# Kernel optimization log

Measured on AMD Instinct MI355X. Metric: run time of the kernel, lower is better.

## Reference

```python
import math
import jax, jax.numpy as jnp
from jax import lax
import numpy as np

D_MODEL = 1024
BATCH = 32
SEQ = 2048
DEPTH = 1
DEC_BATCH = 8
DEC_SEQ = 16
PAST_LEN = 4096

CHUNK = 64
D_FF = 2816
SSD_EXPAND = 2
D_INNER = SSD_EXPAND * D_MODEL
SSD_HEAD_DIM = 64
SSD_HEADS = D_INNER // SSD_HEAD_DIM
SSD_GROUPS = 8
SSD_HPG = SSD_HEADS // SSD_GROUPS
SSD_STATE = 128
CONV_K = 4
CONV_DIM = D_INNER + 2 * SSD_GROUPS * SSD_STATE
POOL_WINDOWS = (2, 4, 8, 16)
POOL_GROUPS = 4
D_POOL = D_MODEL
POOL_GROUP_DIM = D_POOL // POOL_GROUPS
POOL_BUF = max(POOL_WINDOWS) - 1
N_BRANCHES = 2
D_IN_PROJ = D_INNER + CONV_DIM + SSD_HEADS + D_POOL + N_BRANCHES * D_MODEL
EPS = 1e-6


def _rms_norm(x, g):
    xf = x.astype(jnp.float32)
    y = xf * lax.rsqrt(jnp.mean(xf * xf, axis=-1, keepdims=True) + EPS)
    return (y * g.astype(jnp.float32)).astype(x.dtype)


def _grouped_rms_norm(x, g):
    b, t, _ = x.shape
    xf = x.astype(jnp.float32).reshape(b, t, SSD_GROUPS, D_INNER // SSD_GROUPS)
    y = xf * lax.rsqrt(jnp.mean(xf * xf, axis=-1, keepdims=True) + EPS)
    return (y.reshape(b, t, D_INNER) * g.astype(jnp.float32)).astype(x.dtype)


def _swiglu(x, w_gate, w_up, w_down):
    return (jax.nn.silu(x @ w_gate) * (x @ w_up)) @ w_down


def _causal_dwconv(x, buf, w, b):
    t = x.shape[1]
    xp = jnp.concatenate([buf.astype(x.dtype), x], axis=1)
    out = b.astype(x.dtype)
    for k in range(CONV_K):
        out = out + xp[:, k:k + t] * w[k]
    return out, xp[:, -(CONV_K - 1):]


def _ssd_scan(xh, dt, a, bm, cm, h0):
    b, t = xh.shape[0], xh.shape[1]
    blk = min(CHUNK, t)
    nc = t // blk
    xg = xh.reshape(b, nc, blk, SSD_GROUPS, SSD_HPG, SSD_HEAD_DIM)
    dtg = dt.reshape(b, nc, blk, SSD_GROUPS, SSD_HPG)
    bc = bm.reshape(b, nc, blk, SSD_GROUPS, SSD_STATE)
    cc = cm.reshape(b, nc, blk, SSD_GROUPS, SSD_STATE)
    a_cs = jnp.cumsum(dtg * a.reshape(SSD_GROUPS, SSD_HPG), axis=2)
    xdt = xg * dtg[..., None]
    seg = a_cs[:, :, :, None] - a_cs[:, :, None, :]
    causal = jnp.tril(jnp.ones((blk, blk), dtype=bool))[:, :, None, None]
    decay = jnp.exp(jnp.where(causal, seg, -jnp.inf))
    scores = jnp.einsum('bclgn,bcsgn->bclsg', cc, bc)
    y_diag = jnp.einsum('bclsg,bclsgh,bcsghp->bclghp', scores, decay, xdt)
    decay_to_end = jnp.exp(a_cs[:, :, -1:] - a_cs)
    blk_states = jnp.einsum('bclgn,bclgh,bclghp->bcghpn', bc, decay_to_end, xdt)
    blk_decay = jnp.exp(a_cs[:, :, -1])

    def step(h, inp):
        st, dec = inp
        return dec[..., None, None] * h + st, h

    h0g = h0.reshape(b, SSD_GROUPS, SSD_HPG, SSD_HEAD_DIM, SSD_STATE)
    h_fin, h_prev = lax.scan(step, h0g, (jnp.moveaxis(blk_states, 1, 0), jnp.moveaxis(blk_decay, 1, 0)))
    h_prev = jnp.moveaxis(h_prev, 0, 1)
    y_off = jnp.einsum('bclgn,bclgh,bcghpn->bclghp', cc, jnp.exp(a_cs), h_prev)
    y = (y_diag + y_off).reshape(b, t, SSD_HEADS, SSD_HEAD_DIM)
    return y, h_fin.reshape(b, SSD_HEADS, SSD_HEAD_DIM, SSD_STATE)


def _multiscale_pool(u, buf, pos0):
    t = u.shape[1]
    up = jnp.concatenate([buf.astype(u.dtype), u], axis=1)
    cs = jnp.cumsum(up.astype(jnp.float32), axis=1)
    cs = jnp.pad(cs, ((0, 0), (1, 0), (0, 0)))
    pos = pos0 + jnp.arange(t, dtype=jnp.int32)
    outs = []
    for gi, k in enumerate(POOL_WINDOWS):
        sl = slice(gi * POOL_GROUP_DIM, (gi + 1) * POOL_GROUP_DIM)
        lo = POOL_BUF + 1 - k
        wsum = cs[:, POOL_BUF + 1:POOL_BUF + 1 + t, sl] - cs[:, lo:lo + t, sl]
        cnt = jnp.minimum(pos + 1, k).astype(jnp.float32)[None, :, None]
        outs.append(wsum / cnt)
    pooled = jnp.concatenate(outs, axis=-1).astype(u.dtype) - u
    return pooled, up[:, -POOL_BUF:]


def _mixer(h, conv_buf, ssm_state, pool_buf, pos0, p):
    b, t, _ = h.shape
    proj = h @ p['w_in']
    cuts = np.cumsum([D_INNER, CONV_DIM, SSD_HEADS, D_POOL, D_MODEL]).tolist()
    z, xbc, dt_raw, u_pool, g_a, g_b = jnp.split(proj, cuts, axis=-1)
    xbc, new_conv = _causal_dwconv(xbc, conv_buf, p['conv_w'], p['conv_b'])
    xbc = jax.nn.silu(xbc)
    xs, bm, cm = jnp.split(xbc, [D_INNER, D_INNER + SSD_GROUPS * SSD_STATE], axis=-1)
    xh = xs.reshape(b, t, SSD_HEADS, SSD_HEAD_DIM).astype(jnp.float32)
    dt = jax.nn.softplus(dt_raw.astype(jnp.float32) + p['dt_bias'].astype(jnp.float32))
    a = -jnp.exp(p['a_log'].astype(jnp.float32))
    y, new_ssm = _ssd_scan(xh, dt, a,
                           bm.reshape(b, t, SSD_GROUPS, SSD_STATE).astype(jnp.float32),
                           cm.reshape(b, t, SSD_GROUPS, SSD_STATE).astype(jnp.float32),
                           ssm_state.astype(jnp.float32))
    y = y + p['d_skip'].astype(jnp.float32)[:, None] * xh
    y = y.reshape(b, t, D_INNER).astype(h.dtype) * jax.nn.silu(z)
    y_a = _grouped_rms_norm(y, p['ssd_norm_g']) @ p['w_proj_ssd']
    pooled, new_pool = _multiscale_pool(u_pool, pool_buf, pos0)
    mixed = jnp.einsum('btgc,gcd->btgd', pooled.reshape(b, t, POOL_GROUPS, POOL_GROUP_DIM), p['pool_mix'])
    y_b = (mixed.reshape(b, t, D_POOL) * p['pool_scale']) @ p['w_proj_pool']
    gate_a = jax.nn.sigmoid(g_a.astype(jnp.float32)).astype(h.dtype)
    gate_b = jax.nn.sigmoid(g_b.astype(jnp.float32)).astype(h.dtype)
    out = (gate_a * y_a + gate_b * y_b) @ p['w_out']
    return out, new_conv, new_ssm.astype(ssm_state.dtype), new_pool


def _layer(x, conv_buf, ssm_state, pool_buf, pos0, p):
    f1 = _swiglu(_rms_norm(x, p['ffn1_pre_g']), p['ffn1_w_gate'], p['ffn1_w_up'], p['ffn1_w_down'])
    x = x + 0.5 * _rms_norm(f1, p['ffn1_post_g'])
    m, new_conv, new_ssm, new_pool = _mixer(_rms_norm(x, p['mix_pre_g']), conv_buf, ssm_state, pool_buf, pos0, p)
    x = x + _rms_norm(m, p['mix_post_g'])
    f2 = _swiglu(_rms_norm(x, p['ffn2_pre_g']), p['ffn2_w_gate'], p['ffn2_w_up'], p['ffn2_w_down'])
    x = x + 0.5 * _rms_norm(f2, p['ffn2_post_g'])
    return x, new_conv, new_ssm, new_pool


def setup_inputs(seed: int = 0) -> dict:
    key = jax.random.key(seed)
    ks = jax.random.split(key, 40)

    def nrm(k, shape, scale=1.0):
        return jax.random.normal(k, shape, jnp.float32) * scale

    def gain(k, n):
        return 1.0 + 0.02 * jax.random.normal(k, (DEPTH, n), jnp.float32)

    dt0 = jnp.exp(jax.random.uniform(ks[20], (DEPTH, SSD_HEADS), jnp.float32, math.log(1e-3), math.log(1e-1)))
    return {
        'x_prompt': nrm(ks[0], (BATCH, SEQ, D_MODEL)),
        'x_sample': nrm(ks[1], (DEC_BATCH, DEC_SEQ, D_MODEL)),
        'cache_conv': nrm(ks[2], (DEPTH, DEC_BATCH, CONV_K - 1, CONV_DIM)),
        'state_ssm': nrm(ks[3], (DEPTH, DEC_BATCH, SSD_HEADS, SSD_HEAD_DIM, SSD_STATE), 0.1),
        'cache_pool': nrm(ks[4], (DEPTH, DEC_BATCH, POOL_BUF, D_POOL)),
        'ffn1_pre_g': gain(ks[5], D_MODEL),
        'ffn1_post_g': gain(ks[6], D_MODEL),
        'ffn1_w_gate': nrm(ks[7], (DEPTH, D_MODEL, D_FF), D_MODEL ** -0.5),
        'ffn1_w_up': nrm(ks[8], (DEPTH, D_MODEL, D_FF), D_MODEL ** -0.5),
        'ffn1_w_down': nrm(ks[9], (DEPTH, D_FF, D_MODEL), D_FF ** -0.5),
        'mix_pre_g': gain(ks[10], D_MODEL),
        'mix_post_g': gain(ks[11], D_MODEL),
        'w_in': nrm(ks[12], (DEPTH, D_MODEL, D_IN_PROJ), D_MODEL ** -0.5),
        'conv_w': nrm(ks[13], (DEPTH, CONV_K, CONV_DIM), CONV_K ** -0.5),
        'conv_b': nrm(ks[14], (DEPTH, CONV_DIM), 0.02),
        'dt_bias': dt0 + jnp.log(-jnp.expm1(-dt0)),
        'a_log': jnp.log(jax.random.uniform(ks[15], (DEPTH, SSD_HEADS), jnp.float32, 1.0, 16.0)),
        'd_skip': 1.0 + 0.1 * jax.random.normal(ks[16], (DEPTH, SSD_HEADS), jnp.float32),
        'ssd_norm_g': gain(ks[17], D_INNER),
        'w_proj_ssd': nrm(ks[18], (DEPTH, D_INNER, D_MODEL), D_INNER ** -0.5),
        'pool_mix': nrm(ks[19], (DEPTH, POOL_GROUPS, POOL_GROUP_DIM, POOL_GROUP_DIM), POOL_GROUP_DIM ** -0.5),
        'pool_scale': 1.0 + 0.1 * jax.random.normal(ks[21], (DEPTH, D_POOL), jnp.float32),
        'w_proj_pool': nrm(ks[22], (DEPTH, D_POOL, D_MODEL), D_POOL ** -0.5),
        'w_out': nrm(ks[23], (DEPTH, D_MODEL, D_MODEL), D_MODEL ** -0.5),
        'ffn2_pre_g': gain(ks[24], D_MODEL),
        'ffn2_post_g': gain(ks[25], D_MODEL),
        'ffn2_w_gate': nrm(ks[26], (DEPTH, D_MODEL, D_FF), D_MODEL ** -0.5),
        'ffn2_w_up': nrm(ks[27], (DEPTH, D_MODEL, D_FF), D_MODEL ** -0.5),
        'ffn2_w_down': nrm(ks[28], (DEPTH, D_FF, D_MODEL), D_FF ** -0.5),
    }


def reference(x_prompt, x_sample, cache_conv, state_ssm, cache_pool,
              ffn1_pre_g, ffn1_post_g, ffn1_w_gate, ffn1_w_up, ffn1_w_down,
              mix_pre_g, mix_post_g, w_in, conv_w, conv_b, dt_bias, a_log, d_skip,
              ssd_norm_g, w_proj_ssd, pool_mix, pool_scale, w_proj_pool, w_out,
              ffn2_pre_g, ffn2_post_g, ffn2_w_gate, ffn2_w_up, ffn2_w_down):
    y_p, y_s = x_prompt, x_sample
    bp = x_prompt.shape[0]
    conv_p, ssm_p, pool_p, conv_s, ssm_s, pool_s = [], [], [], [], [], []
    for i in range(DEPTH):
        p = {
            'ffn1_pre_g': ffn1_pre_g[i], 'ffn1_post_g': ffn1_post_g[i],
            'ffn1_w_gate': ffn1_w_gate[i], 'ffn1_w_up': ffn1_w_up[i], 'ffn1_w_down': ffn1_w_down[i],
            'mix_pre_g': mix_pre_g[i], 'mix_post_g': mix_post_g[i], 'w_in': w_in[i],
            'conv_w': conv_w[i], 'conv_b': conv_b[i], 'dt_bias': dt_bias[i], 'a_log': a_log[i],
            'd_skip': d_skip[i], 'ssd_norm_g': ssd_norm_g[i], 'w_proj_ssd': w_proj_ssd[i],
            'pool_mix': pool_mix[i], 'pool_scale': pool_scale[i], 'w_proj_pool': w_proj_pool[i],
            'w_out': w_out[i],
            'ffn2_pre_g': ffn2_pre_g[i], 'ffn2_post_g': ffn2_post_g[i],
            'ffn2_w_gate': ffn2_w_gate[i], 'ffn2_w_up': ffn2_w_up[i], 'ffn2_w_down': ffn2_w_down[i],
        }
        zc = jnp.zeros((bp, CONV_K - 1, CONV_DIM), x_prompt.dtype)
        zs = jnp.zeros((bp, SSD_HEADS, SSD_HEAD_DIM, SSD_STATE), x_prompt.dtype)
        zp = jnp.zeros((bp, POOL_BUF, D_POOL), x_prompt.dtype)
        y_p, c1, s1, q1 = _layer(y_p, zc, zs, zp, 0, p)
        y_s, c2, s2, q2 = _layer(y_s, cache_conv[i], state_ssm[i], cache_pool[i], PAST_LEN, p)
        conv_p.append(c1); ssm_p.append(s1); pool_p.append(q1)
        conv_s.append(c2); ssm_s.append(s2); pool_s.append(q2)
    new_conv_prompt = jnp.stack(conv_p)
    new_ssm_prompt = jnp.stack(ssm_p)
    new_pool_prompt = jnp.stack(pool_p)
    new_conv_sample = jnp.stack(conv_s)
    new_ssm_sample = jnp.stack(ssm_s)
# ... rest of the reference not shown
```

## Files before the change

### kernel.hip

```cpp
#include <hip/hip_runtime.h>
#include <hip/hip_cooperative_groups.h>
#include <cstdio>
#include <cstdint>
namespace cg = cooperative_groups;
namespace pg8 {
#define PG8_LAS __attribute__((address_space(3)))
typedef unsigned short bf16_t;
typedef short bf16x8 __attribute__((ext_vector_type(8)));
typedef float f32x4 __attribute__((ext_vector_type(4)));
typedef unsigned u32x4 __attribute__((ext_vector_type(4)));
constexpr int BM = 256, BK = 64, HALF = 128, HTB = HALF * BK * 2  , STAGE_BYTES = 8 * HTB, NXCD = 8, WGM = 8;

__host__ __device__ __forceinline__ int lds_byte(int r, int c) { const int st = (r >> 4) * 2 + (c >> 5), rr = r & 15, cc = c & 31, ob = rr * 64 + cc * 2; return st * 1024 + (ob ^ (((ob >> 9) & 1) << 5)); }
__host__ __device__ __forceinline__ void stage_rc(int b, int& R, int& C) { const int st = b / 1024, sb = b % 1024, swz = sb ^ (((sb >> 9) & 1) << 5); R = (st >> 1) * 16 + swz / 64; C = (st & 1) * 32 + (swz % 64) / 2; }
__host__ __device__ __forceinline__ int perm32(int rho) { const int n = rho >> 4, i = rho & 15; return 8 * (i >> 2) + 4 * n + (i & 3); }

struct Unit { int pm, pn; };
struct Gemm { const bf16_t* A; const bf16_t* Bt; int M, N, K; int ablk; };

struct StaticOrder {
    int nM, nN, nwg, G, c;
    __host__ __device__ void init(int M, int N, int G_, int c_) { nM = M / BM; nN = N / BM; nwg = nM * nN; G = G_; c = c_; }
    __host__ __device__ bool next(int i, Unit& u) const {
        const long L = (long)i * G + c; if (L >= nwg) return false;
// ... 325 lines not shown
}

__device__ __forceinline__ void wcomb_task(const float* mix, const float* scale, const float* wpp, bf16_t* WC, int task, int lane) {
    const int nb = task & 15, klb = (task >> 4) & 31, g = task >> 9;
    const int n = nb * 64 + lane, kl0 = klb * 8;
    float acc[8];
#pragma unroll
    for (int i = 0; i < 8; ++i) acc[i] = 0.f;
    const float* mrow = mix + ((size_t)g * 256 + kl0) * 256;
    for (int j = 0; j < 256; j += 4) {
        const f32x4 sc4 = *(const f32x4*)(scale + 256 * g + j);
        float w[4];
#pragma unroll
        for (int e = 0; e < 4; ++e) w[e] = sc4[e] * wpp[(size_t)(256 * g + j + e) * 1024 + n];
#pragma unroll
        for (int i = 0; i < 8; ++i) { const f32x4 m4 = *(const f32x4*)(mrow + i * 256 + j);
            acc[i] += (m4[0] * w[0] + m4[1] * w[1]) + (m4[2] * w[2] + m4[3] * w[3]); }
    }
    u32x4 o; o.x = pk2(acc[0], acc[1]); o.y = pk2(acc[2], acc[3]); o.z = pk2(acc[4], acc[5]); o.w = pk2(acc[6], acc[7]);
    *(u32x4*)(WC + (size_t)n * 1024 + 256 * g + kl0) = o;
}

__device__ __forceinline__ void norm_row_to_bf16(const float* xrow, bf16_t* orow, int lane) {
    const f32x4* xr = (const f32x4*)xrow + lane;
    f32x4 v[4]; float s = 0.f;
#pragma unroll
    for (int j = 0; j < 4; ++j) { v[j] = xr[64 * j]; s += (v[j].x * v[j].x + v[j].y * v[j].y) + (v[j].z * v[j].z + v[j].w * v[j].w); }
    const float rstd = rsqrtf(wave_sum(s) * (1.f / DM) + EPS);
    u32x2* o8 = (u32x2*)orow + lane;
#pragma unroll
    for (int j = 0; j < 4; ++j) { u32x2 w; w.x = pk2(v[j].x * rstd, v[j].y * rstd); w.y = pk2(v[j].z * rstd, v[j].w * rstd); o8[64 * j] = w; }
}

__device__ __forceinline__ void post_row(const float* xin, const bf16_t* frow, const float* gpost, float c, float* xout, bf16_t* xb, int lane) {
    const f32x4* xr = (const f32x4*)xin + lane; const u32x2* fr = (const u32x2*)frow + lane; const f32x4* gr = (const f32x4*)gpost + lane;
    f32x4 f[4]; float s = 0.f;
#pragma unroll
    for (int j = 0; j < 4; ++j) { const u32x2 w = fr[64 * j]; f[j] = (f32x4){bflo(w.x), bfhi(w.x), bflo(w.y), bfhi(w.y)}; s += (f[j].x * f[j].x + f[j].y * f[j].y) + (f[j].z * f[j].z + f[j].w * f[j].w); }
    const float rf = c * rsqrtf(wave_sum(s) * (1.f / DM) + EPS);
    f32x4 v[4]; float s2 = 0.f;
#pragma unroll
    for (int j = 0; j < 4; ++j) { v[j] = xr[64 * j] + f[j] * rf * gr[64 * j]; s2 += (v[j].x * v[j].x + v[j].y * v[j].y) + (v[j].z * v[j].z + v[j].w * v[j].w); }
    f32x4* xo = (f32x4*)xout + lane;
#pragma unroll
    for (int j = 0; j < 4; ++j) xo[64 * j] = v[j];
    if (xb) {
        const float rstd = rsqrtf(wave_sum(s2) * (1.f / DM) + EPS);
        u32x2* o8 = (u32x2*)xb + lane;
#pragma unroll
        for (int j = 0; j < 4; ++j) { u32x2 w; w.x = pk2(v[j].x * rstd, v[j].y * rstd); w.y = pk2(v[j].z * rstd, v[j].w * rstd); o8[64 * j] = w; }
    }
}


template <int R>
__device__ __forceinline__ void post_rows(const float* xin, const bf16_t* frow, const float* gpost, float c, float* xout, bf16_t* xb, int lane) {
    f32x4 f[R][4], v[R][4]; float s[R];
#pragma unroll
    for (int r = 0; r < R; ++r) { const u32x2* fr = (const u32x2*)(frow + (size_t)r * DM) + lane; const f32x4* xr = (const f32x4*)(xin + (size_t)r * DM) + lane;
#pragma unroll
        for (int j = 0; j < 4; ++j) { const u32x2 w = fr[64 * j]; f[r][j] = (f32x4){bflo(w.x), bfhi(w.x), bflo(w.y), bfhi(w.y)}; v[r][j] = xr[64 * j]; } }
    f32x4 g[4];
#pragma unroll
    for (int j = 0; j < 4; ++j) g[j] = ((const f32x4*)gpost + lane)[64 * j];
#pragma unroll
    for (int r = 0; r < R; ++r) { s[r] = 0.f;
#pragma unroll
        for (int j = 0; j < 4; ++j) s[r] += (f[r][j].x * f[r][j].x + f[r][j].y * f[r][j].y) + (f[r][j].z * f[r][j].z + f[r][j].w * f[r][j].w); }
#pragma unroll
    for (int o = 1; o < 64; o <<= 1) {
#pragma unroll
        for (int r = 0; r < R; ++r) s[r] += __shfl_xor(s[r], o); }
    float s2[R];
#pragma unroll
    for (int r = 0; r < R; ++r) { const float rf = c * rsqrtf(s[r] * (1.f / DM) + EPS); s2[r] = 0.f; f32x4* xo = (f32x4*)(xout + (size_t)r * DM) + lane;
#pragma unroll
        for (int j = 0; j < 4; ++j) { v[r][j] = v[r][j] + f[r][j] * rf * g[j]; s2[r] += (v[r][j].x * v[r][j].x + v[r][j].y * v[r][j].y) + (v[r][j].z * v[r][j].z + v[r][j].w * v[r][j].w); xo[64 * j] = v[r][j]; } }
    if (xb) {
#pragma unroll
        for (int o = 1; o < 64; o <<= 1) {
#pragma unroll
            for (int r = 0; r < R; ++r) s2[r] += __shfl_xor(s2[r], o); }
#pragma unroll
        for (int r = 0; r < R; ++r) { const float rstd = rsqrtf(s2[r] * (1.f / DM) + EPS); u32x2* o8 = (u32x2*)(xb + (size_t)r * DM) + lane;
#pragma unroll
            for (int j = 0; j < 4; ++j) { u32x2 w; w.x = pk2(v[r][j].x * rstd, v[r][j].y * rstd); w.y = pk2(v[r][j].z * rstd, v[r][j].w * rstd); o8[64 * j] = w; } }
    }
}
template <int R>
__device__ __forceinline__ void norm_rows_to_bf16(const float* xrow, bf16_t* orow, float* rn, int lane) {
    f32x4 v[R][4]; float s[R];
#pragma unroll
    for (int r = 0; r < R; ++r) { const f32x4* xr = (const f32x4*)(xrow + (size_t)r * DM) + lane; s[r] = 0.f;
#pragma unroll
        for (int j = 0; j < 4; ++j) v[r][j] = xr[64 * j]; }
#pragma unroll
    for (int r = 0; r < R; ++r)
#pragma unroll
        for (int j = 0; j < 4; ++j) s[r] += (v[r][j].x * v[r][j].x + v[r][j].y * v[r][j].y) + (v[r][j].z * v[r][j].z + v[r][j].w * v[r][j].w);
#pragma unroll
    for (int o = 1; o < 64; o <<= 1) {
#pragma unroll
        for (int r = 0; r < R; ++r) s[r] += __shfl_xor(s[r], o); }
#pragma unroll
    for (int r = 0; r < R; ++r) { const float ms = s[r] * (1.f / DM) + EPS; const float rstd = rsqrtf(ms); u32x2* o8 = (u32x2*)(orow + (size_t)r * DM) + lane; if (lane == 0) rn[r] = ms * rstd;
#pragma unroll
        for (int j = 0; j < 4; ++j) { u32x2 w; w.x = pk2(v[r][j].x * rstd, v[r][j].y * rstd); w.y = pk2(v[r][j].z * rstd, v[r][j].w * rstd); o8[64 * j] = w; } }
}


template <int R, bool FINAL>
__device__ __forceinline__ void post_rows2(bf16_t* xb, float* rn, const bf16_t* frow, const float* gpost, float c, float* yout, int lane) {
    f32x4 f[R][4], v[R][4]; float s[R], rnv[R];
#pragma unroll
    for (int r = 0; r < R; ++r) { const u32x2* fr = (const u32x2*)(frow + (size_t)r * DM) + lane; const u32x2* xr = (const u32x2*)(xb + (size_t)r * DM) + lane; rnv[r] = rn[r];
#pragma unroll
        for (int j = 0; j < 4; ++j) { const u32x2 w = fr[64 * j]; f[r][j] = (f32x4){bflo(w.x), bfhi(w.x), bflo(w.y), bfhi(w.y)}; const u32x2 x = xr[64 * j]; v[r][j] = (f32x4){bflo(x.x), bfhi(x.x), bflo(x.y), bfhi(x.y)}; } }
    f32x4 g[4];
#pragma unroll
    for (int j = 0; j < 4; ++j) g[j] = ((const f32x4*)gpost + lane)[64 * j];
#pragma unroll
    for (int r = 0; r < R; ++r) { s[r] = 0.f;
#pragma unroll
        for (int j = 0; j < 4; ++j) s[r] += (f[r][j].x * f[r][j].x + f[r][j].y * f[r][j].y) + (f[r][j].z * f[r][j].z + f[r][j].w * f[r][j].w); }
#pragma unroll
    for (int o = 1; o < 64; o <<= 1) {
#pragma unroll
        for (int r = 0; r < R; ++r) s[r] += __shfl_xor(s[r], o); }
    float s2[R];
#pragma unroll
    for (int r = 0; r < R; ++r) { const float rf = c * rsqrtf(s[r] * (1.f / DM) + EPS); s2[r] = 0.f;
#pragma unroll
        for (int j = 0; j < 4; ++j) { v[r][j] = v[r][j] * rnv[r] + f[r][j] * rf * g[j]; s2[r] += (v[r][j].x * v[r][j].x + v[r][j].y * v[r][j].y) + (v[r][j].z * v[r][j].z + v[r][j].w * v[r][j].w); }
        if (FINAL) { f32x4* yo = (f32x4*)(yout + (size_t)r * DM) + lane;
#pragma unroll
            for (int j = 0; j < 4; ++j) yo[64 * j] = v[r][j]; } }
    if (!FINAL) {
#pragma unroll
        for (int o = 1; o < 64; o <<= 1) {
#pragma unroll
            for (int r = 0; r < R; ++r) s2[r] += __shfl_xor(s2[r], o); }
#pragma unroll
        for (int r = 0; r < R; ++r) { const float ms = s2[r] * (1.f / DM) + EPS; const float rstd = rsqrtf(ms); u32x2* o8 = (u32x2*)(xb + (size_t)r * DM) + lane;
#pragma unroll
            for (int j = 0; j < 4; ++j) { u32x2 w; w.x = pk2(v[r][j].x * rstd, v[r][j].y * rstd); w.y = pk2(v[r][j].z * rstd, v[r][j].w * rstd); o8[64 * j] = w; }
            if (lane == 0) rn[r] = ms * rstd; }
    }
}

constexpr int XS_OFF = 0, XS_P = 544;
constexpr int BS_OFF = 34816, RB_P = 288;
constexpr int CS_OFF = 53248;
constexpr int S_OFF = 71680, RC_P = 272;
constexpr int YS_OFF = CS_OFF, YS_P = 528;
constexpr int TAB_OFF = 89088;
constexpr int MF_OFF = 94208;
static_assert(MF_OFF >= TAB_OFF + 4 * 1024 + 64 && MF_OFF + 24576 <= 131072, "ssd lds 2");
static_assert(YS_OFF + 64 * YS_P <= TAB_OFF && S_OFF + 64 * RC_P <= TAB_OFF && TAB_OFF + 4 * 1024 + 64 <= 131072, "ssd lds");
typedef short s16x4 __attribute__((ext_vector_type(4)));
__device__ __forceinline__ bf16x8 tr_frag(const LAS unsigned char* p0, const LAS unsigned char* p1) {
    const s16x4 a = __builtin_amdgcn_ds_read_tr16_b64_v4i16((LAS s16x4*)p0), b = __builtin_amdgcn_ds_read_tr16_b64_v4i16((LAS s16x4*)p1);
    return __builtin_shufflevector(a, b, 0, 1, 2, 3, 4, 5, 6, 7);
}

__device__ __forceinline__ int crow(int reg, int h) { return (reg & 3) + 8 * (reg >> 2) + 4 * h; }
#define MFMA32(a, b, c) __builtin_amdgcn_mfma_f32_32x32x16_bf16((a), (b), (c), 0, 0, 0)

__device__ __forceinline__ void ssd_item(LAS unsigned char* lds, const bf16_t* XBC, bf16_t* ZY, const float* DT, int row0, int T, int g,
                                         const float* h0  , const float* convc  , float* ssm_out  ,
                                         const float* conv_w, const float* conv_b, const float* a_log, const float* d_skip) {
    const int tid = threadIdx.x, lane = tid & 63, wave = __builtin_amdgcn_readfirstlane(tid >> 6);
    const int hh = wave >> 1, ph = wave & 1, half = lane >> 5, r31 = lane & 31;
    const int cq = tid & 127, rq = wave >> 1, lc = 4 * cq;
    const int seg = lc < 256 ? 0 : (lc < 384 ? 1 : 2);
    const int col0 = seg == 0 ? 256 * g + lc : (seg == 1 ? 2048 + 128 * g + (lc - 256) : 3072 + 128 * g + (lc - 384));
    const int pitchA = seg == 0 ? XS_P : RB_P;
    LAS unsigned char* const pRM = lds + (seg == 0 ? XS_OFF + lc * 2 : (seg == 1 ? BS_OFF + (lc - 256) * 2 : CS_OFF + (lc - 384) * 2)) + 16 * rq * pitchA;
    const float a_h = -__expf(a_log[4 * g + hh]);
    const float a_scan = -__expf(a_log[4 * g + (wave & 3)]);
    const float Dh = d_skip[4 * g + hh];
    (void)a_h;
    f32x16 hT[4];
    {
        const float* hb = h0 ? h0 + ((size_t)hh * 64 + 32 * ph + r31) * 128 + 4 * half : nullptr;
#pragma unroll
        for (int nb = 0; nb < 4; ++nb)
#pragma unroll
            for (int q = 0; q < 4; ++q) { f32x4 v = {0.f, 0.f, 0.f, 0.f}; if (hb) v = *(const f32x4*)(hb + 32 * nb + 8 * q);
                hT[nb][4 * q] = v[0]; hT[nb][4 * q + 1] = v[1]; hT[nb][4 * q + 2] = v[2]; hT[nb][4 * q + 3] = v[3]; }
    }
    LAS unsigned char* const pYs = lds + YS_OFF + (4 * half) * YS_P + (64 * hh + 32 * ph + r31) * 2;
    const LAS unsigned char* const pCs = lds + CS_OFF + r31 * RB_P + (4 * half) * 2;
    const int trq = (lane & 15) >> 2, trp = lane & 3, trb = (lane >> 4) & 1;
    const LAS unsigned char* const pXf = lds + XS_OFF + (8 * half + trq) * XS_P + (64 * hh + 32 * ph + 16 * trb + 4 * trp) * 2;
    const LAS unsigned char* const pBt = lds + BS_OFF + (8 * half + trq) * RB_P + (16 * trb + 4 * trp) * 2;
    const LAS unsigned char* const pS = lds + S_OFF + r31 * RC_P + (8 * half) * 4;
    LAS float* dtL = (LAS float*)(lds + TAB_OFF); LAS float* acsL = dtL + 256; LAS float* eacsL = dtL + 512; LAS float* wL = dtL + 768; LAS float* eAL = dtL + 1024;
    const int nch = (T + 63) >> 6;
    for (int c = 0; c < nch; ++c) {
        const int t0 = 64 * c; const int valid = (T - t0) < 64 ? (T - t0) : 64;
        {
            const int rb = 16 * rq;
            u32x2 raw[19];
#pragma unroll
            for (int j = 0; j < 19; ++j) { const int t = t0 + rb - 3 + j;
                raw[j] = (u32x2){0u, 0u};
                if (t >= 0 && t < T) raw[j] = *(const u32x2*)(XBC + (size_t)(row0 + t) * CONVD + col0); }
            f32x4 cw[4];
#pragma unroll
            for (int k = 0; k < 4; ++k) cw[k] = *(const f32x4*)(conv_w + k * CONVD + col0);
            const f32x4 cb = *(const f32x4*)(conv_b + col0);
#pragma unroll
            for (int r = 0; r < 16; r += 2) {
                f32x4 xw5[5];
#pragma unroll
                for (int j = 0; j < 5; ++j) { const int t = t0 + rb - 3 + r + j; const u32x2 w = raw[r + j];
                    xw5[j] = (f32x4){bflo(w.x), bfhi(w.x), bflo(w.y), bfhi(w.y)};
                    if (t < 0 && convc) xw5[j] = *(const f32x4*)(convc + (3 + t) * CONVD + col0); }
                f32x4 o0 = cb + cw[0] * xw5[0] + cw[1] * xw5[1] + cw[2] * xw5[2] + cw[3] * xw5[3];
                f32x4 o1 = cb + cw[0] * xw5[1] + cw[1] * xw5[2] + cw[2] * xw5[3] + cw[3] * xw5[4];
                o0 = silu4(o0); o1 = silu4(o1);
                if (valid < 64) { if (rb + r >= valid) o0 = (f32x4){0.f, 0.f, 0.f, 0.f}; if (rb + r + 1 >= valid) o1 = (f32x4){0.f, 0.f, 0.f, 0.f}; }
                *(LAS u32x2*)(pRM + r * pitchA) = (u32x2){pk2(o0[0], o0[1]), pk2(o0[2], o0[3])}; *(LAS u32x2*)(pRM + (r + 1) * pitchA) = (u32x2){pk2(o1[0], o1[1]), pk2(o1[2], o1[3])};
                __builtin_amdgcn_sched_barrier(0);
            }
        }
        if (wave < 4) {
            const float dtv = lane < valid ? DT[(size_t)(row0 + t0 + lane) * 32 + 4 * g + wave] : 0.f;
            float cs = dtv;
#pragma unroll
            for (int o = 1; o < 64; o <<= 1) { const float t = __shfl_up(cs, o); if (lane >= o) cs += t; }
            const float acs = a_scan * cs; const float tot = __shfl(acs, 63);
            dtL[wave * 64 + lane] = dtv; acsL[wave * 64 + lane] = acs; eacsL[wave * 64 + lane] = __expf(acs); wL[wave * 64 + lane] = dtv * __expf(tot - acs);
            if (lane == 0) eAL[wave] = __expf(tot);
        }
        __syncthreads();
        {
            const int fr = lane & 15, fq = lane >> 4;
#pragma unroll
            for (int tt = 0; tt < 2; ++tt) { const int t = 2 * wave + tt, lt = t >> 2, st = t & 3;
                {
                    f32x4 sacc = {0.f, 0.f, 0.f, 0.f};
#pragma unroll
                    for (int ks = 0; ks < 4; ++ks) {
                        const bf16x8 af = *(const LAS bf16x8*)(lds + CS_OFF + (16 * lt + fr) * RB_P + (32 * ks + 8 * fq) * 2);
                        const bf16x8 bfr = *(const LAS bf16x8*)(lds + BS_OFF + (16 * st + fr) * RB_P + (32 * ks + 8 * fq) * 2);
                        sacc = __builtin_amdgcn_mfma_f32_16x16x32_bf16(af, bfr, sacc, 0, 0, 0);
                    }
#pragma unroll
                    for (int j = 0; j < 4; ++j) *(LAS float*)(lds + S_OFF + (16 * lt + 4 * fq + j) * RC_P + (16 * st + fr) * 4) = sacc[j];
                }
            }
        }
        __syncthreads();
#pragma unroll 1
        for (int it3 = 0; it3 < 3; ++it3) {
            const int fi = ph + 2 * it3;
            const int lt = fi >= 2 ? 1 : 0, ks = lt ? fi - 2 : fi;
            const int l = 32 * lt + r31; const float acs_l = acsL[hh * 64 + l];
            const int s0 = 16 * ks + 8 * half;
            const LAS float* sp = (const LAS float*)(pS + (32 * lt) * RC_P + (16 * ks) * 4);
            const f32x4 sv0 = *(const LAS f32x4*)sp, sv1 = *(const LAS f32x4*)(sp + 4);
            const f32x4 as0 = *(const LAS f32x4*)(acsL + hh * 64 + s0), as1 = *(const LAS f32x4*)(acsL + hh * 64 + s0 + 4);
            const f32x4 d0 = *(const LAS f32x4*)(dtL + hh * 64 + s0), d1 = *(const LAS f32x4*)(dtL + hh * 64 + s0 + 4);
            float mv[8];
            if (lt == 1 && ks < 2) {
#pragma unroll
                for (int j = 0; j < 8; ++j) { const float sv = j < 4 ? sv0[j & 3] : sv1[j & 3], as = j < 4 ? as0[j & 3] : as1[j & 3], dd = j < 4 ? d0[j & 3] : d1[j & 3];
                    mv[j] = sv * __expf(acs_l - as) * dd; }
            } else {
                const float dl0 = (float)(l - s0);
#pragma unroll
                for (int j = 0; j < 8; ++j) { const float sv = j < 4 ? sv0[j & 3] : sv1[j & 3], as = j < 4 ? as0[j & 3] : as1[j & 3], dd = j < 4 ? d0[j & 3] : d1[j & 3];
                    const float dl = dl0 - (float)j;
                    const float maskf = fminf(fmaxf(dl + 1.f, 0.f), 1.f);
                    const float diagf = fmaxf(1.f - fabsf(dl), 0.f);
                    mv[j] = sv * __expf(fminf(acs_l - as, 0.f)) * dd * maskf + Dh * diagf; }
            }
            u32x4 ap; ap.x = pk2(mv[0], mv[1]); ap.y = pk2(mv[2], mv[3]); ap.z = pk2(mv[4], mv[5]); ap.w = pk2(mv[6], mv[7]);
            *(LAS u32x4*)(lds + MF_OFF + ((hh * 6 + fi) * 64 + lane) * 16) = ap;
        }
        f32x16 y[2];
#pragma unroll
        for (int lt = 0; lt < 2; ++lt)
#pragma unroll
            for (int i = 0; i < 16; ++i) y[lt][i] = 0.f;
#pragma unroll
        for (int nb = 0; nb < 4; ++nb)
#pragma unroll
            for (int s = 0; s < 2; ++s) {
                u32x4 bp; bp.x = pk2(hT[nb][8 * s + 0], hT[nb][8 * s + 1]); bp.y = pk2(hT[nb][8 * s + 2], hT[nb][8 * s + 3]); bp.z = pk2(hT[nb][8 * s + 4], hT[nb][8 * s + 5]); bp.w = pk2(hT[nb][8 * s + 6], hT[nb][8 * s + 7]);
                const bf16x8 bfrag = __builtin_bit_cast(bf16x8, bp);
#pragma unroll
                for (int lt = 0; lt < 2; ++lt) {
                    const LAS unsigned char* cp = pCs + (32 * lt) * RB_P + (32 * nb + 16 * s) * 2;
                    const u32x2 lo = *(const LAS u32x2*)cp, hi = *(const LAS u32x2*)(cp + 16);
                    const bf16x8 afrag = __builtin_bit_cast(bf16x8, (u32x4){lo.x, lo.y, hi.x, hi.y});
                    y[lt] = MFMA32(afrag, bfrag, y[lt]);
                }
                __builtin_amdgcn_sched_barrier(0);
            }
#pragma unroll
        for (int lt = 0; lt < 2; ++lt)
#pragma unroll
            for (int q = 0; q < 4; ++q) { const f32x4 e = *(const LAS f32x4*)(eacsL + hh * 64 + 32 * lt + 8 * q + 4 * half);
#pragma unroll
                for (int j = 0; j < 4; ++j) y[lt][4 * q + j] *= e[j]; }
        bf16x8 xf[4];
#pragma unroll
        for (int ks = 0; ks < 4; ++ks) xf[ks] = tr_frag(pXf + (16 * ks) * XS_P, pXf + (16 * ks + 4) * XS_P);
        __syncthreads();
#pragma unroll
        for (int fi = 0; fi < 6; ++fi) { const int lt = fi >= 2 ? 1 : 0, ks = lt ? fi - 2 : fi;
            const bf16x8 mf = *(const LAS bf16x8*)(lds + MF_OFF + ((hh * 6 + fi) * 64 + lane) * 16);
            y[lt] = MFMA32(mf, xf[ks], y[lt]); }
        __syncthreads();
#pragma unroll
        for (int lt = 0; lt < 2; ++lt)
#pragma unroll
            for (int i = 0; i < 16; ++i)
                *(LAS bf16_t*)(pYs + (32 * lt + (i & 3) + 8 * (i >> 2)) * YS_P) = (bf16_t)(pk2(y[lt][i], 0.f) & 0xffffu);
        const int nl = tid >> 3, npart = tid & 7;
        u32x4 zr[4];
        {
            const bf16_t* zp = ZY + (size_t)(row0 + t0 + (nl < valid ? nl : 0)) * DINNER + 256 * g + 32 * npart;
#pragma unroll
            for (int q = 0; q < 4; ++q) zr[q] = *(const u32x4*)(zp + 8 * q);
        }
        {
            const float eA = eAL[hh];
#pragma unroll
            for (int nb = 0; nb < 4; ++nb)
#pragma unroll
                for (int i = 0; i < 16; ++i) hT[nb][i] *= eA;
            bf16x8 xw[4];
#pragma unroll
            for (int ks = 0; ks < 4; ++ks) { const u32x4 xr = __builtin_bit_cast(u32x4, xf[ks]);
                const f32x4 w0 = *(const LAS f32x4*)(wL + hh * 64 + 16 * ks + 8 * half), w1 = *(const LAS f32x4*)(wL + hh * 64 + 16 * ks + 8 * half + 4);
                u32x4 o; o.x = pk2(bflo(xr.x) * w0[0], bfhi(xr.x) * w0[1]); o.y = pk2(bflo(xr.y) * w0[2], bfhi(xr.y) * w0[3]); o.z = pk2(bflo(xr.z) * w1[0], bfhi(xr.z) * w1[1]); o.w = pk2(bflo(xr.w) * w1[2], bfhi(xr.w) * w1[3]);
                xw[ks] = __builtin_bit_cast(bf16x8, o); }
#pragma unroll
            for (int nb = 0; nb < 4; ++nb)
#pragma unroll
                for (int ks = 0; ks < 4; ++ks) {
                    const bf16x8 af = tr_frag(pBt + (16 * ks) * RB_P + 64 * nb, pBt + (16 * ks + 4) * RB_P + 64 * nb);
                    hT[nb] = MFMA32(af, xw[ks], hT[nb]);
                }
        }
        __syncthreads();
        {
            float gv[32]; float ss = 0.f;
#pragma unroll
            for (int q = 0; q < 4; ++q) { const u32x4 yv = *(const LAS u32x4*)(lds + YS_OFF + nl * YS_P + npart * 64 + q * 16);
                const f32x4 za = {bflo(zr[q].x), bfhi(zr[q].x), bflo(zr[q].y), bfhi(zr[q].y)}, zb = {bflo(zr[q].z), bfhi(zr[q].z), bflo(zr[q].w), bfhi(zr[q].w)};
                const f32x4 ya = {bflo(yv.x), bfhi(yv.x), bflo(yv.y), bfhi(yv.y)}, yb = {bflo(yv.z), bfhi(yv.z), bflo(yv.w), bfhi(yv.w)};
                const f32x4 ga = ya * pg8::silu4(za), gb = yb * pg8::silu4(zb);
#pragma unroll
                for (int e = 0; e < 4; ++e) { gv[8 * q + e] = ga[e]; gv[8 * q + 4 + e] = gb[e]; ss += ga[e] * ga[e] + gb[e] * gb[e]; } }
            ss += __shfl_xor(ss, 1); ss += __shfl_xor(ss, 2); ss += __shfl_xor(ss, 4);
            const float rstd = rsqrtf(ss * (1.f / 256.f) + EPS);
            if (nl < valid) {
                bf16_t* op = ZY + (size_t)(row0 + t0 + nl) * DINNER + 256 * g + 32 * npart;
#pragma unroll
                for (int q = 0; q < 4; ++q) { u32x4 o; o.x = pk2(gv[8 * q] * rstd, gv[8 * q + 1] * rstd); o.y = pk2(gv[8 * q + 2] * rstd, gv[8 * q + 3] * rstd); o.z = pk2(gv[8 * q + 4] * rstd, gv[8 * q + 5] * rstd); o.w = pk2(gv[8 * q + 6] * rstd, gv[8 * q + 7] * rstd);
                    *(u32x4*)(op + 8 * q) = o; }
            }
        }
        __syncthreads();
    }
    {
        float* sb = ssm_out + ((size_t)hh * 64 + 32 * ph + r31) * 128 + 4 * half;
#pragma unroll
        for (int nb = 0; nb < 4; ++nb)
#pragma unroll
            for (int q = 0; q < 4; ++q) *(f32x4*)(sb + 32 * nb + 8 * q) = (f32x4){hT[nb][4 * q], hT[nb][4 * q + 1], hT[nb][4 * q + 2], hT[nb][4 * q + 3]};
    }
}

__device__ __forceinline__ void load8(const bf16_t* p, float (&v)[8]) { const u32x4 w = *(const u32x4*)p; v[0] = bflo(w.x); v[1] = bfhi(w.x); v[2] = bflo(w.y); v[3] = bfhi(w.y); v[4] = bflo(w.z); v[5] = bfhi(w.z); v[6] = bflo(w.w); v[7] = bfhi(w.w); }
__device__ __forceinline__ void pool_task(const bf16_t* U, bf16_t* PL, int row0, int T, int t0, int hsel, int pos0, const float* cache  , int lane) {
    const int o = hsel * 64 + lane, col = 8 * o, gi = o >> 5, k = 2 << gi;
    float ws[8];
#pragma unroll
    for (int i = 0; i < 8; ++i) ws[i] = 0.f;
    for (int j = 1; j < k; ++j) { const int t = t0 - j; float v[8];
        if (t >= 0) { load8(U + (size_t)(row0 + t) * DM + col, v); }
        else if (cache) { const f32x4 a = *(const f32x4*)(cache + (15 + t) * DM + col), b = *(const f32x4*)(cache + (15 + t) * DM + col + 4); v[0] = a[0]; v[1] = a[1]; v[2] = a[2]; v[3] = a[3]; v[4] = b[0]; v[5] = b[1]; v[6] = b[2]; v[7] = b[3]; }
        else {
#pragma unroll
            for (int i = 0; i < 8; ++i) v[i] = 0.f; }
#pragma unroll
        for (int i = 0; i < 8; ++i) ws[i] += v[i]; }
    const int nr = (T - t0) < 64 ? (T - t0) : 64;
    for (int r0 = 0; r0 < nr; r0 += 8) {
        u32x4 cu[8], ol[8];
#pragma unroll
        for (int r = 0; r < 8; ++r) { const int t = t0 + r0 + r, to = t - k + 1;
            cu[r] = *(const u32x4*)(U + (size_t)(row0 + t) * DM + col);
            ol[r] = (u32x4){0u, 0u, 0u, 0u};
            if (to >= 0) ol[r] = *(const u32x4*)(U + (size_t)(row0 + to) * DM + col); }
#pragma unroll
        for (int r = 0; r < 8; ++r) { const int t = t0 + r0 + r, to = t - k + 1;
            float cur[8] = {bflo(cu[r].x), bfhi(cu[r].x), bflo(cu[r].y), bfhi(cu[r].y), bflo(cu[r].z), bfhi(cu[r].z), bflo(cu[r].w), bfhi(cu[r].w)};
            float old[8] = {bflo(ol[r].x), bfhi(ol[r].x), bflo(ol[r].y), bfhi(ol[r].y), bflo(ol[r].z), bfhi(ol[r].z), bflo(ol[r].w), bfhi(ol[r].w)};
            if (to < 0 && cache) { const f32x4 a = *(const f32x4*)(cache + (15 + to) * DM + col), b = *(const f32x4*)(cache + (15 + to) * DM + col + 4); old[0] = a[0]; old[1] = a[1]; old[2] = a[2]; old[3] = a[3]; old[4] = b[0]; old[5] = b[1]; old[6] = b[2]; old[7] = b[3]; }
            const int pc = pos0 + t + 1; const float inv = 1.0f / (float)(pc < k ? pc : k);
            float pv[8];
#pragma unroll
            for (int i = 0; i < 8; ++i) { ws[i] += cur[i]; pv[i] = ws[i] * inv - cur[i]; ws[i] -= old[i]; }
            u32x4 w; w.x = pk2(pv[0], pv[1]); w.y = pk2(pv[2], pv[3]); w.z = pk2(pv[4], pv[5]); w.w = pk2(pv[6], pv[7]);
            *(u32x4*)(PL + (size_t)(row0 + t) * DM + col) = w; }
    }
}

enum { SM_SWIGLU = 0, SM_BF16 = 1, SM_WIN1 = 2, SM_WIN2 = 3, SM_GATE0 = 4, SM_GATE1 = 5 };
constexpr int SMR_P = 36, SMT_OFF = 8 * 32 * SMR_P * 4, SMT_P = 33;
template <int MODE>
__device__ __forceinline__ void small_gemm(LAS unsigned char* lds, const bf16_t* A, const bf16_t* Bt, int N, int K,
                                           bf16_t* O0, bf16_t* O1, float* OF, const float* bias) {
    int tid_ = threadIdx.x; asm volatile("" : "+v"(tid_));
    const int tid = tid_, lane = tid & 63, wave = __builtin_amdgcn_readfirstlane(tid >> 6), r31 = lane & 31, half = lane >> 5;
    const int ntiles = 4 * (N >> 5), ksl = K >> 3, nsteps = ksl >> 4;
    LAS float* red = (LAS float*)lds; LAS float* tile = (LAS float*)(lds + SMT_OFF);
    for (int t = blockIdx.x; t < ntiles; t += gridDim.x) {
        const int mq = t & 3, n0 = (t >> 2) << 5;
        const bf16_t* bp = Bt + (size_t)(n0 + r31) * K + wave * ksl + 8 * half;
        const bf16_t* ap = A + (size_t)(32 * mq + r31) * K + wave * ksl + 8 * half;
        f32x16 acc;
#pragma unroll
        for (int i = 0; i < 16; ++i) acc[i] = 0.f;
#pragma unroll 8
        for (int s = 0; s < nsteps; ++s) {
            const bf16x8 bfr = *(const bf16x8*)(bp + 16 * s), afr = *(const bf16x8*)(ap + 16 * s);
            acc = MFMA32(bfr, afr, acc);
        }
#pragma unroll
        for (int q = 0; q < 4; ++q) *(LAS f32x4*)(red + (wave * 32 + r31) * SMR_P + 8 * q + 4 * half) = (f32x4){acc[4 * q], acc[4 * q + 1], acc[4 * q + 2], acc[4 * q + 3]};
        __syncthreads();
        { const int m = tid >> 4, n = 2 * (tid & 15); float s0 = 0.f, s1 = 0.f;
#pragma unroll
          for (int w = 0; w < 8; ++w) { s0 += red[(w * 32 + m) * SMR_P + n]; s1 += red[(w * 32 + m) * SMR_P + n + 1]; }
          tile[m * SMT_P + n] = s0; tile[m * SMT_P + n + 1] = s1; }
        __syncthreads();
        {
            const int m = tid >> 4, j = tid & 15, n = 2 * j; const size_t row = (size_t)MP + 32 * mq + m;
            if (MODE == SM_SWIGLU) {
                const int pn = n0 >> 8, c0 = n0 & 255, bj = c0 >> 7, wc = (c0 >> 5) & 3;
                const int h = 128 * pn + 32 * wc + 8 * (j >> 2) + 4 * bj + (j & 3);
                const float g = tile[m * SMT_P + j], u = tile[m * SMT_P + 16 + j];
                O0[row * DFF + h] = (bf16_t)(pk2(fast_silu(g) * u, 0.f) & 0xffffu);
            } else {
                float v0 = tile[m * SMT_P + n], v1 = tile[m * SMT_P + n + 1]; const int np = n0 + n;
                if (MODE == SM_BF16) { *(unsigned*)(O0 + row * DM + np) = pk2(v0, v1); }
                if (MODE == SM_WIN1) {
                    if (np < 2048) *(unsigned*)(O0 + row * 2048 + np) = pk2(v0, v1);
                    else if (np < 6144) *(unsigned*)(O1 + row * 4096 + (np - 2048)) = pk2(v0, v1);
                    else { const int c = np - 6144; v0 += bias[c]; v1 += bias[c + 1];
                        OF[row * 32 + c] = fmaxf(v0, 0.f) + log1pf(expf(-fabsf(v0))); OF[row * 32 + c + 1] = fmaxf(v1, 0.f) + log1pf(expf(-fabsf(v1))); }
                }
                if (MODE == SM_WIN2) { const int tt = np >> 10; if (tt) { v0 = fast_sigmoid(v0); v1 = fast_sigmoid(v1); }
                    *(unsigned*)(O0 + (size_t)tt * MT * 1024 + row * DM + (np & 1023)) = pk2(v0, v1); }
                if (MODE == SM_GATE0) { unsigned* p = (unsigned*)(O0 + row * DM + np); const unsigned g = *p; *p = pk2(bflo(g) * v0, bfhi(g) * v1); }
                if (MODE == SM_GATE1) { unsigned* p = (unsigned*)(O0 + row * DM + np); const unsigned g = *p, tt = *(const unsigned*)(O1 + row * DM + np);
                    *p = pk2(bflo(tt) + bflo(g) * v0, bfhi(tt) + bfhi(g) * v1); }
            }
        }
    }
    __syncthreads();
}


constexpr int SM16_P = 20;
template <int MODE>
__device__ __forceinline__ void small_gemm16(LAS unsigned char* lds, const bf16_t* A, const bf16_t* Bt, int K, bf16_t* O0, const bf16_t* O1) {
    int tid_ = threadIdx.x; asm volatile("" : "+v"(tid_));
    const int tid = tid_, lane = tid & 63, wave = __builtin_amdgcn_readfirstlane(tid >> 6), r15 = lane & 15, kq = lane >> 4;
    const int ksl = K >> 3, nsteps = ksl >> 5;
    LAS float* red = (LAS float*)lds;
    for (int t = blockIdx.x; t < 256; t += gridDim.x) {
        const int mq = t & 3, n0 = (t >> 2) << 4;
        const bf16_t* bp = Bt + (size_t)(n0 + r15) * K + wave * ksl + 8 * kq;
        const bf16_t* ap = A + (size_t)(32 * mq + r15) * K + wave * ksl + 8 * kq;
        f32x4 acc0 = {0.f, 0.f, 0.f, 0.f}, acc1 = {0.f, 0.f, 0.f, 0.f};
#pragma unroll 4
        for (int s = 0; s < nsteps; ++s) {
            const bf16x8 bfr = *(const bf16x8*)(bp + 32 * s), a0 = *(const bf16x8*)(ap + 32 * s), a1 = *(const bf16x8*)(ap + (size_t)16 * K + 32 * s);
            acc0 = __builtin_amdgcn_mfma_f32_16x16x32_bf16(bfr, a0, acc0, 0, 0, 0);
            acc1 = __builtin_amdgcn_mfma_f32_16x16x32_bf16(bfr, a1, acc1, 0, 0, 0);
        }
        *(LAS f32x4*)(red + (wave * 32 + r15) * SM16_P + 4 * kq) = acc0;
        *(LAS f32x4*)(red + (wave * 32 + 16 + r15) * SM16_P + 4 * kq) = acc1;
        __syncthreads();
        {
            const int m = tid >> 4, n = tid & 15; float v = 0.f;
#pragma unroll
            for (int w = 0; w < 8; ++w) v += red[(w * 32 + m) * SM16_P + n];
            const size_t idx = ((size_t)MP + 32 * mq + m) * DM + n0 + n;
            if (MODE == SM_BF16) O0[idx] = (bf16_t)(pk2(v, 0.f) & 0xffffu);
            if (MODE == SM_GATE0) O0[idx] = (bf16_t)(pk2(bflo((unsigned)O0[idx]) * v, 0.f) & 0xffffu);
            if (MODE == SM_GATE1) O0[idx] = (bf16_t)(pk2(bflo((unsigned)O1[idx]) + bflo((unsigned)O0[idx]) * v, 0.f) & 0xffffu);
        }
        __syncthreads();
    }
}

#define RLX_AGENT __ATOMIC_RELAXED, __HIP_MEMORY_SCOPE_AGENT
#define XB_TMO      128
#define XB_XCNT(j)  (256  + 64 * (j))
#define XB_XSUB(j)  (1280 + 64 * (j))
#define XB_XGEN(j)  (2304 + 64 * (j))
#define XB_TOP      3328
#define XB_TOPGEN   3392
#define XCD_BAR_WORDS 3456
#define XB_SPIN_CAP (1u << 18)

__device__ __forceinline__ unsigned xb_ld(unsigned* p)              { return __hip_atomic_load(p, __ATOMIC_RELAXED, __HIP_MEMORY_SCOPE_AGENT); }
__device__ __forceinline__ unsigned xb_add(unsigned* p, unsigned v) { return __hip_atomic_fetch_add(p, v, __ATOMIC_RELAXED, __HIP_MEMORY_SCOPE_AGENT); }
__device__ __forceinline__ unsigned xb_xcc_id() { return (unsigned)__builtin_amdgcn_s_getreg((3 << 11) | 20) & 0xFu; }
#define XB_SPIN(cond, bar) do { unsigned _sp = 0; while (cond) { __builtin_amdgcn_s_sleep(1); \
// ... 202 lines not shown
```

Measured before the change: 4.707 ms.

## Software-pipeline SSD chunk loop: prefetch next chunk's xBC/dt during output stage

Restructures the chunked SSD scan so chunk 0's conv and dt preprocessing runs before the loop. Each later chunk's global xBC and dt loads are issued before the current chunk's gated-RMSNorm output stage, and its conv+SiLU and dt cumsum run afterwards. The Y staging buffer moves to a separate LDS region, so writing the next chunk's conv output no longer conflicts with reading Y. This hides global load latency behind output work at the cost of more live registers (raw[19] held across the output stage). Thread indices are recomputed inside the loop through an asm barrier, presumably to limit register pressure.

New measurement: 4.671 ms (median of 2 runs). No clear change (-0.8%).

```diff
diff --git a/kernel.hip b/kernel.hip
--- a/kernel.hip
+++ b/kernel.hip
@@ -501,11 +501,11 @@
 constexpr int BS_OFF = 34816, RB_P = 288;
 constexpr int CS_OFF = 53248;
 constexpr int S_OFF = 71680, RC_P = 272;
-constexpr int YS_OFF = CS_OFF, YS_P = 528;
+constexpr int YS_OFF = 94208, YS_P = 528;
 constexpr int TAB_OFF = 89088;
 constexpr int MF_OFF = 94208;
 static_assert(MF_OFF >= TAB_OFF + 4 * 1024 + 64 && MF_OFF + 24576 <= 131072, "ssd lds 2");
-static_assert(YS_OFF + 64 * YS_P <= TAB_OFF && S_OFF + 64 * RC_P <= TAB_OFF && TAB_OFF + 4 * 1024 + 64 <= 131072, "ssd lds");
+static_assert(YS_OFF + 64 * YS_P <= 131072 && S_OFF + 64 * RC_P <= TAB_OFF && TAB_OFF + 4 * 1024 + 64 <= 131072, "ssd lds");
 typedef short s16x4 __attribute__((ext_vector_type(4)));
 __device__ __forceinline__ bf16x8 tr_frag(const LAS unsigned char* p0, const LAS unsigned char* p1) {
     const s16x4 a = __builtin_amdgcn_ds_read_tr16_b64_v4i16((LAS s16x4*)p0), b = __builtin_amdgcn_ds_read_tr16_b64_v4i16((LAS s16x4*)p1);
@@ -546,15 +546,15 @@
     const LAS unsigned char* const pS = lds + S_OFF + r31 * RC_P + (8 * half) * 4;
     LAS float* dtL = (LAS float*)(lds + TAB_OFF); LAS float* acsL = dtL + 256; LAS float* eacsL = dtL + 512; LAS float* wL = dtL + 768; LAS float* eAL = dtL + 1024;
     const int nch = (T + 63) >> 6;
-    for (int c = 0; c < nch; ++c) {
-        const int t0 = 64 * c; const int valid = (T - t0) < 64 ? (T - t0) : 64;
-        {
+    {
+        const int tA = 0, vA = T < 64 ? T : 64;
+        u32x2 raw[19];
             const int rb = 16 * rq;
-            u32x2 raw[19];
-#pragma unroll
-            for (int j = 0; j < 19; ++j) { const int t = t0 + rb - 3 + j;
+#pragma unroll
+            for (int j = 0; j < 19; ++j) { const int t = tA + rb - 3 + j;
                 raw[j] = (u32x2){0u, 0u};
                 if (t >= 0 && t < T) raw[j] = *(const u32x2*)(XBC + (size_t)(row0 + t) * CONVD + col0); }
+            const float dtvA = (wave < 4 && lane < vA) ? DT[(size_t)(row0 + tA + lane) * 32 + 4 * g + (wave & 3)] : 0.f;
             f32x4 cw[4];
 #pragma unroll
             for (int k = 0; k < 4; ++k) cw[k] = *(const f32x4*)(conv_w + k * CONVD + col0);
@@ -563,19 +563,18 @@
             for (int r = 0; r < 16; r += 2) {
                 f32x4 xw5[5];
 #pragma unroll
-                for (int j = 0; j < 5; ++j) { const int t = t0 + rb - 3 + r + j; const u32x2 w = raw[r + j];
+                for (int j = 0; j < 5; ++j) { const int t = tA + rb - 3 + r + j; const u32x2 w = raw[r + j];
                     xw5[j] = (f32x4){bflo(w.x), bfhi(w.x), bflo(w.y), bfhi(w.y)};
                     if (t < 0 && convc) xw5[j] = *(const f32x4*)(convc + (3 + t) * CONVD + col0); }
                 f32x4 o0 = cb + cw[0] * xw5[0] + cw[1] * xw5[1] + cw[2] * xw5[2] + cw[3] * xw5[3];
                 f32x4 o1 = cb + cw[0] * xw5[1] + cw[1] * xw5[2] + cw[2] * xw5[3] + cw[3] * xw5[4];
                 o0 = silu4(o0); o1 = silu4(o1);
-                if (valid < 64) { if (rb + r >= valid) o0 = (f32x4){0.f, 0.f, 0.f, 0.f}; if (rb + r + 1 >= valid) o1 = (f32x4){0.f, 0.f, 0.f, 0.f}; }
+                if (vA < 64) { if (rb + r >= vA) o0 = (f32x4){0.f, 0.f, 0.f, 0.f}; if (rb + r + 1 >= vA) o1 = (f32x4){0.f, 0.f, 0.f, 0.f}; }
                 *(LAS u32x2*)(pRM + r * pitchA) = (u32x2){pk2(o0[0], o0[1]), pk2(o0[2], o0[3])}; *(LAS u32x2*)(pRM + (r + 1) * pitchA) = (u32x2){pk2(o1[0], o1[1]), pk2(o1[2], o1[3])};
                 __builtin_amdgcn_sched_barrier(0);
             }
-        }
         if (wave < 4) {
-            const float dtv = lane < valid ? DT[(size_t)(row0 + t0 + lane) * 32 + 4 * g + wave] : 0.f;
+            const float dtv = dtvA;
             float cs = dtv;
 #pragma unroll
             for (int o = 1; o < 64; o <<= 1) { const float t = __shfl_up(cs, o); if (lane >= o) cs += t; }
@@ -583,7 +582,23 @@
             dtL[wave * 64 + lane] = dtv; acsL[wave * 64 + lane] = acs; eacsL[wave * 64 + lane] = __expf(acs); wL[wave * 64 + lane] = dtv * __expf(tot - acs);
             if (lane == 0) eAL[wave] = __expf(tot);
         }
-        __syncthreads();
+    }
+    __syncthreads();
+    for (int c = 0; c < nch; ++c) {
+        const int t0 = 64 * c; const int valid = (T - t0) < 64 ? (T - t0) : 64;
+        int tl_ = threadIdx.x; asm volatile("" : "+v"(tl_));
+        const int tid = tl_, lane = tid & 63, half = lane >> 5, r31 = lane & 31;
+        const int cq = tid & 127, lc = 4 * cq;
+        const int seg = lc < 256 ? 0 : (lc < 384 ? 1 : 2);
+        const int col0 = seg == 0 ? 256 * g + lc : (seg == 1 ? 2048 + 128 * g + (lc - 256) : 3072 + 128 * g + (lc - 384));
+        const int pitchA = seg == 0 ? XS_P : RB_P;
+        LAS unsigned char* const pRM = lds + (seg == 0 ? XS_OFF + lc * 2 : (seg == 1 ? BS_OFF + (lc - 256) * 2 : CS_OFF + (lc - 384) * 2)) + 16 * rq * pitchA;
+        LAS unsigned char* const pYs = lds + YS_OFF + (4 * half) * YS_P + (64 * hh + 32 * ph + r31) * 2;
+        const LAS unsigned char* const pCs = lds + CS_OFF + r31 * RB_P + (4 * half) * 2;
+        const int trq = (lane & 15) >> 2, trp = lane & 3, trb = (lane >> 4) & 1;
+        const LAS unsigned char* const pXf = lds + XS_OFF + (8 * half + trq) * XS_P + (64 * hh + 32 * ph + 16 * trb + 4 * trp) * 2;
+        const LAS unsigned char* const pBt = lds + BS_OFF + (8 * half + trq) * RB_P + (16 * trb + 4 * trp) * 2;
+        const LAS unsigned char* const pS = lds + S_OFF + r31 * RC_P + (8 * half) * 4;
         {
             const int fr = lane & 15, fq = lane >> 4;
 #pragma unroll
@@ -697,6 +712,16 @@
                 }
         }
         __syncthreads();
+        const bool nxtc = c + 1 < nch; const int tA = t0 + 64, vA = (T - tA) < 64 ? (T - tA) : 64; const int rb = 16 * rq;
+        u32x2 raw[19]; float dtvA = 0.f;
+        if (nxtc) {
+#pragma unroll
+            for (int j = 0; j < 19; ++j) { const int t = tA + rb - 3 + j;
+                raw[j] = (u32x2){0u, 0u};
+                if (t >= 0 && t < T) raw[j] = *(const u32x2*)(XBC + (size_t)(row0 + t) * CONVD + col0); }
+            if (wave < 4 && lane < vA) dtvA = DT[(size_t)(row0 + tA + lane) * 32 + 4 * g + (wave & 3)];
+        }
+        __builtin_amdgcn_sched_barrier(0);
         {
             float gv[32]; float ss = 0.f;
 #pragma unroll
@@ -714,6 +739,36 @@
                 for (int q = 0; q < 4; ++q) { u32x4 o; o.x = pk2(gv[8 * q] * rstd, gv[8 * q + 1] * rstd); o.y = pk2(gv[8 * q + 2] * rstd, gv[8 * q + 3] * rstd); o.z = pk2(gv[8 * q + 4] * rstd, gv[8 * q + 5] * rstd); o.w = pk2(gv[8 * q + 6] * rstd, gv[8 * q + 7] * rstd);
                     *(u32x4*)(op + 8 * q) = o; }
             }
+        }
+        __builtin_amdgcn_sched_barrier(0);
+        if (nxtc) {
+            f32x4 cw[4];
+#pragma unroll
+            for (int k = 0; k < 4; ++k) cw[k] = *(const f32x4*)(conv_w + k * CONVD + col0);
+            const f32x4 cb = *(const f32x4*)(conv_b + col0);
+#pragma unroll
+            for (int r = 0; r < 16; r += 2) {
+                f32x4 xw5[5];
+#pragma unroll
+                for (int j = 0; j < 5; ++j) { const int t = tA + rb - 3 + r + j; const u32x2 w = raw[r + j];
+                    xw5[j] = (f32x4){bflo(w.x), bfhi(w.x), bflo(w.y), bfhi(w.y)};
+                    if (t < 0 && convc) xw5[j] = *(const f32x4*)(convc + (3 + t) * CONVD + col0); }
+                f32x4 o0 = cb + cw[0] * xw5[0] + cw[1] * xw5[1] + cw[2] * xw5[2] + cw[3] * xw5[3];
+                f32x4 o1 = cb + cw[0] * xw5[1] + cw[1] * xw5[2] + cw[2] * xw5[3] + cw[3] * xw5[4];
+                o0 = silu4(o0); o1 = silu4(o1);
+                if (vA < 64) { if (rb + r >= vA) o0 = (f32x4){0.f, 0.f, 0.f, 0.f}; if (rb + r + 1 >= vA) o1 = (f32x4){0.f, 0.f, 0.f, 0.f}; }
+                *(LAS u32x2*)(pRM + r * pitchA) = (u32x2){pk2(o0[0], o0[1]), pk2(o0[2], o0[3])}; *(LAS u32x2*)(pRM + (r + 1) * pitchA) = (u32x2){pk2(o1[0], o1[1]), pk2(o1[2], o1[3])};
+                __builtin_amdgcn_sched_barrier(0);
+            }
+        if (wave < 4) {
+            const float dtv = dtvA;
+            float cs = dtv;
+#pragma unroll
+            for (int o = 1; o < 64; o <<= 1) { const float t = __shfl_up(cs, o); if (lane >= o) cs += t; }
+            const float acs = a_scan * cs; const float tot = __shfl(acs, 63);
+            dtL[wave * 64 + lane] = dtv; acsL[wave * 64 + lane] = acs; eacsL[wave * 64 + lane] = __expf(acs); wL[wave * 64 + lane] = dtv * __expf(tot - acs);
+            if (lane == 0) eAL[wave] = __expf(tot);
+        }
         }
         __syncthreads();
     }
```
